# Kernel tuning notes

Measured on AMD Instinct MI355X. Metric: run time of the kernel, lower is better.

Reference implementation:

```python
import math
import jax, jax.numpy as jnp
from jax import lax
import numpy as np

D_MODEL = 1024
BATCH = 4
SEQ = 8192
DEPTH = 2
DEC_BATCH = 8
DEC_SEQ = 32
PAST_LEN = 2048

CHUNK = 64
N_MEM = 256
Q_BLOCK = 128
EPS = 1e-6
N_EVEN = (DEPTH + 1) // 2
N_ODD = DEPTH // 2
H_A = 4
DK_A = 128
DV_A = 128
W_A = H_A * DV_A
H_B = 4
DK_B = 64
DV_B = 2 * DK_B
W_B = H_B * DV_B
H_X = 4
DH_X = 128
W_X = H_X * DH_X
W_C = D_MODEL
CONV_W = 31
ALIBI_SLOPES = tuple(2.0 ** (-8.0 * (h + 1) / H_B) for h in range(H_B))
SPLIT_EVEN = (H_A * DK_A, H_A * DK_A, W_A, W_A, W_A, H_A, H_A, 2 * H_B * DK_B, 2 * H_B * DK_B, W_B, W_B, W_X, W_X)
N_IN_EVEN = sum(SPLIT_EVEN)
SPLIT_ODD = (W_C, W_C, W_C, W_X, W_X)
N_IN_ODD = sum(SPLIT_ODD)


def lambda_init(layer):
    return 0.8 - 0.6 * math.exp(-0.3 * layer)


def rmsnorm(x, g):
    xf = x.astype(jnp.float32)
    y = xf * lax.rsqrt(jnp.mean(xf * xf, axis=-1, keepdims=True) + EPS)
    return (y * g.astype(jnp.float32)).astype(x.dtype)


def layernorm(x, g, b):
    xf = x.astype(jnp.float32)
    mu = jnp.mean(xf, axis=-1, keepdims=True)
    var = jnp.mean(jnp.square(xf - mu), axis=-1, keepdims=True)
    y = (xf - mu) * lax.rsqrt(var + EPS) * g.astype(jnp.float32) + b.astype(jnp.float32)
    return y.astype(x.dtype)


def split_cols(y, sizes):
    idx = [int(i) for i in np.cumsum(sizes)[:-1]]
    return jnp.split(y, idx, axis=-1)


def mlstm_chunk(state, inp):
    C0, n0, m0 = state
    q, k, v, ig, lf = inp
    L = q.shape[1]
    b = jnp.cumsum(lf, axis=1).transpose(0, 2, 1)
    it = ig.transpose(0, 2, 1)
    causal = jnp.tril(jnp.ones((L, L), dtype=bool))
    logw = jnp.where(causal, b[..., :, None] - b[..., None, :] + it[..., None, :], -jnp.inf)
    g = b + m0[..., None]
    m = jnp.maximum(g, jnp.max(logw, axis=-1))
    w_intra = jnp.exp(logw - m[..., None])
    w_inter = jnp.exp(g - m)
    s = jnp.einsum('blhd,bshd->bhls', q, k) * w_intra
    num = w_inter[..., None] * jnp.einsum('blhd,bhde->bhle', q, C0) + jnp.einsum('bhls,bshe->bhle', s, v)
    den = w_inter * jnp.einsum('blhd,bhd->bhl', q, n0) + jnp.sum(s, axis=-1)
    h = num / jnp.maximum(jnp.abs(den), jnp.exp(-m))[..., None]
    m_last = m[..., -1]
    decay = jnp.exp(g[..., -1] - m_last)
    w_end = jnp.exp(b[..., -1:] - b + it - m_last[..., None])
    C1 = decay[..., None, None] * C0 + jnp.einsum('bhs,bshd,bshe->bhde', w_end, k, v)
    n1 = decay[..., None] * n0 + jnp.einsum('bhs,bshd->bhd', w_end, k)
    return (C1, n1, m_last), h.transpose(0, 2, 1, 3)


def diff_attn_core(q, k, v, qpos, kpos, lam):
    s = jnp.einsum('bqhcd,bkhcd->bhcqk', q, k).astype(jnp.float32) * (DK_B ** -0.5)
    slopes = jnp.array(ALIBI_SLOPES, dtype=jnp.float32)
    dist = jnp.abs(qpos[:, None] - kpos[None, :]).astype(jnp.float32)
    s = s - slopes[:, None, None, None] * dist
    visible = (kpos // CHUNK)[None, :] <= (qpos // CHUNK)[:, None]
    s = jnp.where(visible, s, -jnp.inf)
    p = jax.nn.softmax(s, axis=-1)
    w = p[:, :, 0] - lam * p[:, :, 1]
    return jnp.einsum('bhqk,bkhd->bqhd', w.astype(v.dtype), v)


def diff_attn_prompt(q, k, v, lam):
    bsz, S = q.shape[0], q.shape[1]
    nb = S // Q_BLOCK
    qb = q.reshape(bsz, nb, Q_BLOCK, H_B, 2, DK_B).swapaxes(0, 1)
    kpos = jnp.arange(S)

    def block(args):
        qblk, j = args
        qpos = j * Q_BLOCK + jnp.arange(Q_BLOCK)
        return diff_attn_core(qblk, k, v, qpos, kpos, lam)

    o = lax.map(block, (qb, jnp.arange(nb)))
    return o.swapaxes(0, 1).reshape(bsz, S, H_B, DV_B)


def memory_kv(mem, g, w_kv, kg):
    bsz, M = mem.shape[0], mem.shape[1]
    kv = rmsnorm(mem, g) @ w_kv
    k, v = jnp.split(kv, 2, axis=-1)
    k = rmsnorm(k.reshape(bsz, M, H_X, DH_X), kg)
    return k, v.reshape(bsz, M, H_X, DH_X)


def cross_attn(q, mem_k, mem_v):
    bsz, L = q.shape[0], q.shape[1]
    s = jnp.einsum('blhd,bmhd->bhlm', q, mem_k.astype(q.dtype)).astype(jnp.float32) * (DH_X ** -0.5)
    p = jax.nn.softmax(s, axis=-1).astype(mem_v.dtype)
    return jnp.einsum('bhlm,bmhd->blhd', p, mem_v).reshape(bsz, L, W_X)


def even_layer(x, mem_k, mem_v, hist, norm_g, w_in, b_ig, b_fg, mlstm_g, qn_g, kn_g,
               lq1, lk1, lq2, lk2, subln_g, w_out, xq_g, lam_init):
    f32 = jnp.float32
    bsz, L = x.shape[0], x.shape[1]
    y = rmsnorm(x, norm_g) @ w_in
    aq, ak, av, ao, az, ai, af, bq, bk, bv, bz, xq, xz = split_cols(y, SPLIT_EVEN)
    qa = aq.reshape(bsz, L, H_A, DK_A).astype(f32)
    ka = ak.reshape(bsz, L, H_A, DK_A).astype(f32) * (DK_A ** -0.5)
    va = av.reshape(bsz, L, H_A, DV_A).astype(f32)
    ig = ai.astype(f32) + b_ig.astype(f32)
    lf = jax.nn.log_sigmoid(af.astype(f32) + b_fg.astype(f32))
    qb = rmsnorm(bq.reshape(bsz, L, H_B, 2, DK_B), qn_g)
    kb = rmsnorm(bk.reshape(bsz, L, H_B, 2, DK_B), kn_g)
    vb = bv.reshape(bsz, L, H_B, DV_B)
    lam = (jnp.exp(jnp.sum(lq1.astype(f32) * lk1.astype(f32)))
           - jnp.exp(jnp.sum(lq2.astype(f32) * lk2.astype(f32))) + lam_init)
    if hist is None:
        state0 = (jnp.zeros((bsz, H_A, DK_A, DV_A), f32), jnp.zeros((bsz, H_A, DK_A), f32),
                  jnp.zeros((bsz, H_A), f32))
        n_chunks = L // CHUNK

        def to_chunks(a):
            return a.reshape(bsz, n_chunks, CHUNK, *a.shape[2:]).swapaxes(0, 1)

        state1, ha = lax.scan(mlstm_chunk, state0, tuple(to_chunks(a) for a in (qa, ka, va, ig, lf)))
        ha = ha.swapaxes(0, 1).reshape(bsz, L, H_A, DV_A)
        ob = diff_attn_prompt(qb, kb, vb, lam)
    else:
        k_past, v_past, C0, n0, m0 = hist
        state1, ha = mlstm_chunk((C0.astype(f32), n0.astype(f32), m0.astype(f32)), (qa, ka, va, ig, lf))
        P = k_past.shape[1]
        k_all = jnp.concatenate([k_past.reshape(bsz, P, H_B, 2, DK_B).astype(kb.dtype), kb], axis=1)
        v_all = jnp.concatenate([v_past.astype(vb.dtype), vb], axis=1)
        ob = diff_attn_core(qb, k_all, v_all, P + jnp.arange(L), jnp.arange(P + L), lam)
    oa = rmsnorm(ha, mlstm_g) * jax.nn.sigmoid(ao.astype(f32)).reshape(bsz, L, H_A, DV_A)
    ob = rmsnorm(ob, subln_g) * (1.0 - lam_init)
    ox = cross_attn(rmsnorm(xq.reshape(bsz, L, H_X, DH_X), xq_g), mem_k, mem_v)
    mixed = jnp.concatenate([
        oa.reshape(bsz, L, W_A).astype(x.dtype) * jax.nn.silu(az),
        ob.reshape(bsz, L, W_B) * jax.nn.silu(bz),
        ox.astype(x.dtype) * jax.nn.silu(xz)], axis=-1)
    C1, n1, m1 = state1
    return x + mixed @ w_out, kb.reshape(bsz, L, H_B, 2 * DK_B), vb, C1, n1, m1


def odd_layer(x, mem_k, mem_v, conv_hist, norm_g, w_in, conv_w, conv_b, ln_g, ln_b, w_out, xq_g):
    bsz, L = x.shape[0], x.shape[1]
    y = rmsnorm(x, norm_g) @ w_in
    cu, cg, cz, xq, xz = split_cols(y, SPLIT_ODD)
    u = cu * jax.nn.sigmoid(cg)
    if conv_hist is None:
        u_pad = jnp.pad(u, ((0, 0), (CONV_W - 1, 0), (0, 0)))
    else:
        u_pad = jnp.concatenate([conv_hist.astype(u.dtype), u], axis=1)
    c = lax.conv_general_dilated(u_pad, conv_w.astype(u.dtype)[:, None, :], (1,), 'VALID',
                                 dimension_numbers=('NWC', 'WIO', 'NWC'),
                                 feature_group_count=W_C) + conv_b
    c = jax.nn.silu(layernorm(c, ln_g, ln_b))
    ox = cross_attn(rmsnorm(xq.reshape(bsz, L, H_X, DH_X), xq_g), mem_k, mem_v)
    mixed = jnp.concatenate([c * jax.nn.silu(cz), ox.astype(x.dtype) * jax.nn.silu(xz)], axis=-1)
    return x + mixed @ w_out, u_pad[:, -(CONV_W - 1):]


def setup_inputs(seed: int = 0) -> dict:
    key = jax.random.key(seed)
    keys = iter(jax.random.split(key, 48))

    def nrm(shape, scale):
        return jax.random.normal(next(keys), shape, jnp.float32) * scale

    def gain(shape):
        return 1.0 + nrm(shape, 0.02)

    d_in_a = W_A + W_B + W_X
    d_in_c = W_C + W_X
    return {
        'x_prompt': nrm((BATCH, SEQ, D_MODEL), 1.0),
        'x_sample': nrm((DEC_BATCH, DEC_SEQ, D_MODEL), 1.0),
        'mem_prompt': nrm((BATCH, N_MEM, D_MODEL), 1.0),
        'cache_xk': nrm((DEPTH, DEC_BATCH, N_MEM, H_X, DH_X), 1.0),
        'cache_xv': nrm((DEPTH, DEC_BATCH, N_MEM, H_X, DH_X), 1.0),
        'cache_k': nrm((N_EVEN, DEC_BATCH, PAST_LEN, H_B, 2 * DK_B), 1.0),
        'cache_v': nrm((N_EVEN, DEC_BATCH, PAST_LEN, H_B, DV_B), 1.0),
        'state_C': nrm((N_EVEN, DEC_BATCH, H_A, DK_A, DV_A), 0.5),
        'state_n': nrm((N_EVEN, DEC_BATCH, H_A, DK_A), 0.3),
        'state_m': nrm((N_EVEN, DEC_BATCH, H_A), 0.5),
        'state_conv': nrm((N_ODD, DEC_BATCH, CONV_W - 1, W_C), 0.5),
        'norm_g': gain((DEPTH, D_MODEL)),
        'w_in_a': nrm((N_EVEN, D_MODEL, N_IN_EVEN), D_MODEL ** -0.5),
        'b_ig': nrm((N_EVEN, H_A), 0.1),
        'b_fg': jnp.linspace(3.0, 6.0, H_A, dtype=jnp.float32)[None, :] + nrm((N_EVEN, H_A), 0.1),
        'mlstm_norm_g': gain((N_EVEN, H_A, DV_A)),
        'qn_g': gain((N_EVEN, DK_B)),
        'kn_g': gain((N_EVEN, DK_B)),
        'lam_q1': nrm((N_EVEN, DK_B), 0.1),
        'lam_k1': nrm((N_EVEN, DK_B), 0.1),
        'lam_q2': nrm((N_EVEN, DK_B), 0.1),
        'lam_k2': nrm((N_EVEN, DK_B), 0.1),
        'subln_g': gain((N_EVEN, DV_B)),
        'w_out_a': nrm((N_EVEN, d_in_a, D_MODEL), d_in_a ** -0.5),
        'w_in_c': nrm((N_ODD, D_MODEL, N_IN_ODD), D_MODEL ** -0.5),
        'conv_w': nrm((N_ODD, CONV_W, W_C), CONV_W ** -0.5),
        'conv_b': nrm((N_ODD, W_C), 0.02),
        'conv_ln_g': gain((N_ODD, W_C)),
# ... rest of the reference not shown
```

## Files before the change

kernel.hip:

```cpp
#include <hip/hip_runtime.h>
#include <hip/hip_cooperative_groups.h>
#include <stdint.h>
#include <stdio.h>
namespace cg = cooperative_groups;

typedef unsigned short u16;
using bf16x8 = __attribute__((ext_vector_type(8))) short;
using f32x4  = __attribute__((ext_vector_type(4))) float;
using f32x16 = __attribute__((ext_vector_type(16))) float;
using u32x4  = __attribute__((ext_vector_type(4))) unsigned;
using u32x2  = __attribute__((ext_vector_type(2))) unsigned;
#define LAS __attribute__((address_space(3)))
#define DEVI __device__ __forceinline__

constexpr int NTOKP = 32768, NTOKS = 256, NTOK = 33024;
constexpr int SEQ = 8192, LSAMP = 32, PAST = 2048, SKP = 2112;
constexpr size_t SEG = (size_t)NTOK * 512;
constexpr int NPAD_A = 5760;
constexpr float EPS = 1e-6f;
constexpr float LOG2E = 1.4426950408889634f;
constexpr size_t O_YP = 0, O_PXK = 33816576, O_PXV = 34865152, O_PK = 35913728, O_PV = 52690944,
  O_PC = 69468160, O_PN = 69730304, O_PM = 69732352, O_PCONV = 69732368, O_SK = 69855248, O_SV = 69986320,
  O_SC = 70117392, O_SN = 70641680, O_SM = 70645776, O_SCONV = 70645808;

// ... 3 lines not shown
  const float* in[34];
  float* out;
  u16 *WtInA, *WtOutA, *WtInC, *WtOutC, *WtMem;
  u16 *xb, *memb;
  u16 *Qa, *Ka, *KaT, *VaT, *Ga, *Qb, *Kb, *VbT, *Gb, *Qx, *Gx;
  u16 *Ks, *VsT, *XK, *XVT, *C0sT;
  float *rs0, *ssq1, *rsmem, *gates, *tabA, *tabB, *mtab, *nhat, *nstate, *kmaxp;
};

DEVI unsigned cvtpk(float lo, float hi) { unsigned r; asm volatile("v_cvt_pk_bf16_f32 %0, %1, %2" : "=v"(r) : "v"(lo), "v"(hi)); return r; }
DEVI float bflo(unsigned u) { return __uint_as_float(u << 16); }
DEVI float bfhi(unsigned u) { return __uint_as_float(u & 0xffff0000u); }
DEVI float bf2f(u16 h) { return __uint_as_float(((unsigned)h) << 16); }
DEVI u16 f2bf(float f) { return (u16)(cvtpk(f, 0.f) & 0xffffu); }
DEVI float sigmoidf_(float x) { return 1.f / (1.f + __expf(-x)); }
DEVI float siluf_(float x) { return x / (1.f + __expf(-x)); }
DEVI float logsigmoidf_(float x) { return fminf(x, 0.f) - log1pf(__expf(-fabsf(x))); }
DEVI float wsum(float v) { for (int o = 32; o; o >>= 1) v += __shfl_xor(v, o); return v; }
DEVI float wmax(float v) { for (int o = 32; o; o >>= 1) v = fmaxf(v, __shfl_xor(v, o)); return v; }
DEVI int pi32(int r) { return (r & ~12) | ((r & 4) << 1) | ((r & 8) >> 1); }
DEVI int klocal(int reg, int h) { return (reg & 3) + 4 * ((reg >> 2) & 1) + 8 * h + 16 * (reg >> 3); }
DEVI int crow(int reg, int h) { return (reg & 3) + 8 * (reg >> 2) + 4 * h; }
DEVI bf16x8 ldg8(const u16* p) { return *reinterpret_cast<const bf16x8*>(p); }
DEVI f32x16 mfma32(bf16x8 a, bf16x8 b, f32x16 c) { return __builtin_amdgcn_mfma_f32_32x32x16_bf16(a, b, c, 0, 0, 0); }
DEVI bf16x8 pack8(const f32x16& x, int s) {
  u32x4 w = {cvtpk(x[8 * s + 0], x[8 * s + 1]), cvtpk(x[8 * s + 2], x[8 * s + 3]), cvtpk(x[8 * s + 4], x[8 * s + 5]), cvtpk(x[8 * s + 6], x[8 * s + 7])};
  return *reinterpret_cast<bf16x8*>(&w);
}
DEVI void lds_barrier() { asm volatile("s_waitcnt lgkmcnt(0)" ::: "memory"); __builtin_amdgcn_s_barrier(); asm volatile("" ::: "memory"); }
DEVI void glds16(const void* g, LAS void* l) { __builtin_amdgcn_global_load_lds((const unsigned*)g, (LAS unsigned*)l, 16, 0, 0); }

template <class F>
DEVI void wtrans(u16* dst, const float* src, const float* g, int K, int Npad, int ldn, F srccol, int gtid, int gsz) {
  const int total = Npad * (K / 32);
  for (int i = gtid; i < total; i += gsz) {
    const int n = i % Npad, kb = i / Npad;
    const int sc = srccol(n);
    float v[32];
#pragma unroll
    for (int j = 0; j < 32; ++j) v[j] = (sc >= 0) ? src[(size_t)(kb * 32 + j) * ldn + sc] : 0.f;
    if (g) {
#pragma unroll
      for (int j = 0; j < 32; ++j) v[j] *= g[kb * 32 + j];
    }
#pragma unroll
    for (int q = 0; q < 4; ++q) {
      u32x4 w = {cvtpk(v[8 * q + 0], v[8 * q + 1]), cvtpk(v[8 * q + 2], v[8 * q + 3]), cvtpk(v[8 * q + 4], v[8 * q + 5]), cvtpk(v[8 * q + 6], v[8 * q + 7])};
      *reinterpret_cast<u32x4*>(dst + (size_t)n * K + kb * 32 + q * 8) = w;
    }
  }
}

DEVI int srccol_in_a(int n) {
  const int t = n >> 7, c = n & 127;
  if (t < 12) return n;
  if (t < 20) { const int j = t - 12; return c < 64 ? 1536 + 64 * j + c : 2048 + 64 * j + (c - 64); }
  if (t < 44) return 2568 + (t - 20) * 128 + c;
  if (t == 44) return c < 8 ? 2560 + c : -1;
  return -1;
}
DEVI int srccol_in_c(int n) {
  const int t = n >> 7, c = n & 127;
  if (t < 16) return c < 64 ? 64 * t + c : 1024 + 64 * t + (c - 64);
  return n;
}

DEVI void phase_prep(const Params& p) {
  const int tid = threadIdx.x, lane = tid & 63;
  const int gtid = blockIdx.x * 256 + tid, gsz = gridDim.x * 256;
  const int gwave = gtid >> 6, nwaves = gsz >> 6;
  wtrans(p.WtInA, p.in[12], p.in[11], 1024, NPAD_A, 5640, [](int n) { return srccol_in_a(n); }, gtid, gsz);
  wtrans(p.WtOutA, p.in[23], nullptr, 1536, 1024, 1024, [](int n) { return n; }, gtid, gsz);
  wtrans(p.WtInC, p.in[24], p.in[11] + 1024, 1024, 4096, 4096, [](int n) { return srccol_in_c(n); }, gtid, gsz);
  wtrans(p.WtOutC, p.in[29], nullptr, 1536, 1024, 1024, [](int n) { return n; }, gtid, gsz);
  for (int l = 0; l < 2; ++l)
    wtrans(p.WtMem + (size_t)l * 1024 * 1024, p.in[31] + (size_t)l * 1024 * 1024, p.in[30] + l * 1024, 1024, 1024, 1024,
           [](int n) { return n; }, gtid, gsz);
  for (int row0 = gwave; row0 < NTOK + 1024; row0 += 4 * nwaves) {
    float4 v[4][4];
    const float* xr[4];
#pragma unroll
    for (int u = 0; u < 4; ++u) {
      const int row = min(row0 + u * nwaves, NTOK + 1023);
      xr[u] = row < NTOKP ? p.in[0] + (size_t)row * 1024 : (row < NTOK ? p.in[1] + (size_t)(row - NTOKP) * 1024 : p.in[2] + (size_t)(row - NTOK) * 1024);
    }
#pragma unroll
    for (int u = 0; u < 4; ++u)
#pragma unroll
      for (int i = 0; i < 4; ++i) v[u][i] = reinterpret_cast<const float4*>(xr[u])[lane + 64 * i];
#pragma unroll
    for (int u = 0; u < 4; ++u) {
      const int row = row0 + u * nwaves;
      float ss = 0.f;
#pragma unroll
      for (int i = 0; i < 4; ++i) ss += v[u][i].x * v[u][i].x + v[u][i].y * v[u][i].y + v[u][i].z * v[u][i].z + v[u][i].w * v[u][i].w;
      ss = wsum(ss);
      if (row < NTOK + 1024) {
        u16* dst = row < NTOK ? p.xb + (size_t)row * 1024 : p.memb + (size_t)(row - NTOK) * 1024;
        float* rsd = row < NTOK ? p.rs0 + row : p.rsmem + (row - NTOK);
        if (lane == 0) *rsd = rsqrtf(ss * (1.f / 1024.f) + EPS);
#pragma unroll
        for (int i = 0; i < 4; ++i) { u32x2 w = {cvtpk(v[u][i].x, v[u][i].y), cvtpk(v[u][i].z, v[u][i].w)}; reinterpret_cast<u32x2*>(dst)[lane + 64 * i] = w; }
      }
    }
  }
  float km0 = 0.f, km1 = 0.f, km2 = 0.f;
  for (int i0 = gtid; i0 < 8 * PAST * 64; i0 += 4 * gsz) {
    float4 a[4], c[4];
#pragma unroll
    for (int u = 0; u < 4; ++u) {
      const int i = i0 + u * gsz;
      const int c8 = i & 63, pp = (i >> 6) & (PAST - 1), b = (i >> 17) & 7;
      const float4* sp = reinterpret_cast<const float4*>(p.in[5] + ((size_t)(b * PAST + pp) * 512 + c8 * 8));
      a[u] = sp[0]; c[u] = sp[1];
    }
#pragma unroll
    for (int u = 0; u < 4; ++u) {
      const int i = i0 + u * gsz;
      if (i < 8 * PAST * 64) {
        const int c8 = i & 63, pp = (i >> 6) & (PAST - 1), b = i >> 17;
        u32x4 w = {cvtpk(a[u].x, a[u].y), cvtpk(a[u].z, a[u].w), cvtpk(c[u].x, c[u].y), cvtpk(c[u].z, c[u].w)};
        *reinterpret_cast<u32x4*>(p.Ks + ((size_t)(b * SKP + pp) * 512 + c8 * 8)) = w;
        float ss = a[u].x * a[u].x + a[u].y * a[u].y + a[u].z * a[u].z + a[u].w * a[u].w + c[u].x * c[u].x + c[u].y * c[u].y + c[u].z * c[u].z + c[u].w * c[u].w;
        ss += __shfl_xor(ss, 1); ss += __shfl_xor(ss, 2); ss += __shfl_xor(ss, 4);
        km0 = fmaxf(km0, ss);
      }
    }
  }
  for (int i0 = gtid; i0 < 8 * 4 * 256 * 128; i0 += 2 * gsz) {
    float v[2][8];
#pragma unroll
    for (int u = 0; u < 2; ++u) {
      const int i = (i0 + u * gsz) & (8 * 4 * 256 * 128 - 1);
      const int dv = i & 127, p8 = (i >> 7) & 255, h = (i >> 15) & 3, b = i >> 17;
#pragma unroll
      for (int j = 0; j < 8; ++j) v[u][j] = p.in[6][((size_t)(b * PAST + p8 * 8 + j) * 4 + h) * 128 + dv];
    }
#pragma unroll
    for (int u = 0; u < 2; ++u) {
      const int i = i0 + u * gsz;
      if (i < 8 * 4 * 256 * 128) {
        const int dv = i & 127, p8 = (i >> 7) & 255, h = (i >> 15) & 3, b = i >> 17;
        u32x4 w = {cvtpk(v[u][0], v[u][1]), cvtpk(v[u][2], v[u][3]), cvtpk(v[u][4], v[u][5]), cvtpk(v[u][6], v[u][7])};
        *reinterpret_cast<u32x4*>(p.VsT + ((size_t)((b * 4 + h) * 128 + dv) * SKP + p8 * 8)) = w;
      }
    }
  }
  for (int i = gtid; i < 4096 * 4; i += gsz) {
    u32x4 z = {0, 0, 0, 0};
    *reinterpret_cast<u32x4*>(p.VsT + ((size_t)(i >> 2) * SKP + 2080 + (i & 3) * 8)) = z;
  }
  for (int i = gtid; i < 8 * 32 * 64; i += gsz) {
    u32x4 z = {0, 0, 0, 0};
    const int c8 = i & 63, r = (i >> 6) & 31, b = i >> 11;
    *reinterpret_cast<u32x4*>(p.Ks + ((size_t)(b * SKP + 2080 + r) * 512 + c8 * 8)) = z;
  }
  for (int i = gtid; i < 2 * 8 * 256 * 64; i += gsz) {
    const int c8 = i & 63, m = (i >> 6) & 255, b = (i >> 14) & 7, l = i >> 17;
    const float4* s = reinterpret_cast<const float4*>(p.in[3] + ((size_t)((l * 8 + b) * 256 + m) * 512 + c8 * 8));
    const float4 a = s[0], c = s[1];
    u32x4 w = {cvtpk(a.x, a.y), cvtpk(a.z, a.w), cvtpk(c.x, c.y), cvtpk(c.z, c.w)};
    *reinterpret_cast<u32x4*>(p.XK + ((size_t)((l * 12 + 4 + b) * 256 + m) * 512 + c8 * 8)) = w;
    float ss = a.x * a.x + a.y * a.y + a.z * a.z + a.w * a.w + c.x * c.x + c.y * c.y + c.z * c.z + c.w * c.w;
    ss += __shfl_xor(ss, 1); ss += __shfl_xor(ss, 2); ss += __shfl_xor(ss, 4); ss += __shfl_xor(ss, 8);
    if (l == 0) km1 = fmaxf(km1, ss); else km2 = fmaxf(km2, ss);
  }
  for (int i = gtid; i < 2 * 8 * 4 * 32 * 128; i += gsz) {
    const int dv = i & 127, m8 = (i >> 7) & 31, h = (i >> 12) & 3, b = (i >> 14) & 7, l = i >> 17;
    float v[8];
#pragma unroll
    for (int j = 0; j < 8; ++j) v[j] = p.in[4][((size_t)((l * 8 + b) * 256 + m8 * 8 + j) * 4 + h) * 128 + dv];
    u32x4 w = {cvtpk(v[0], v[1]), cvtpk(v[2], v[3]), cvtpk(v[4], v[5]), cvtpk(v[6], v[7])};
// ... 58 lines not shown
#pragma unroll
    for (int j = 0; j < 4; ++j) {
      const int r = wr * 64 + m * 16 + fq * 4 + j;
      float s = 1.f;
      if (mode == 1) s = rowscale[brow + r];
      else if (mode == 2) s = rsqrtf(rowscale[brow + r] * (1.f / 1024.f) + EPS);
#pragma unroll
      for (int n = 0; n < 4; ++n) Cs[r * 132 + wc * 64 + n * 16 + fr] = acc[m][n][j] * s;
    }
  __syncthreads();
}

DEVI void st_bf8(u16* dst, const float (&v)[8]) {
  u32x4 w = {cvtpk(v[0], v[1]), cvtpk(v[2], v[3]), cvtpk(v[4], v[5]), cvtpk(v[6], v[7])};
  *reinterpret_cast<u32x4*>(dst) = w;
}
DEVI void st_f8(float* dst, const float (&v)[8]) {
  reinterpret_cast<float4*>(dst)[0] = float4{v[0], v[1], v[2], v[3]};
  reinterpret_cast<float4*>(dst)[1] = float4{v[4], v[5], v[6], v[7]};
}
DEVI void store_transposed(LAS char* lds, u16* dst, size_t ldt, float scale) {
  const LAS float* Cs = (const LAS float*)lds;
  const int c = threadIdx.x & 127, rh = (threadIdx.x >> 7) * 64;
#pragma unroll
  for (int it = 0; it < 8; ++it) {
    const int r0 = rh + it * 8;
    float v[8];
#pragma unroll
    for (int j = 0; j < 8; ++j) v[j] = Cs[(r0 + j) * 132 + c] * scale;
    st_bf8(dst + (size_t)c * ldt + r0, v);
  }
}

DEVI void epi_in_a(const Params& p, LAS char* lds, int brow, int n) {
  const LAS float* Cs = (const LAS float*)lds;
  const int tid = threadIdx.x, cgp = tid & 15, c0 = cgp * 8;
  const bool samp = brow >= NTOKP;
  const int seg = n >> 2, hd = n & 3;
  if (n >= 4 && n < 12) {
    u16* base = (n < 8 ? p.KaT : p.VaT);
    const float sc = (n < 8 ? 0.08838834764831845f : 1.f);
    if (!samp) { const int b = brow >> 13, t0 = brow & 8191; store_transposed(lds, base + ((size_t)(b * 4 + hd) * 128) * SEQ + t0, SEQ, sc); }
    else {
      const int c = tid & 127, rh = (tid >> 7) * 64;
#pragma unroll
      for (int it = 0; it < 8; ++it) {
        const int r0 = rh + it * 8; const int bs = ((brow - NTOKP) + r0) >> 5, t0 = r0 & 31;
        float v[8];
#pragma unroll
        for (int j = 0; j < 8; ++j) v[j] = Cs[(r0 + j) * 132 + c] * sc;
        st_bf8(base + (size_t)NTOKP * 512 + ((size_t)(bs * 4 + hd) * 128 + c) * 32 + t0, v);
      }
    }
  }
  if (seg == 7) {
    if (!samp) { const int b = brow >> 13, t0 = brow & 8191; store_transposed(lds, p.VbT + ((size_t)(b * 4 + hd) * 128) * SEQ + t0, SEQ, 1.f); }
    else {
      const int c = tid & 127, rh = (tid >> 7) * 64;
#pragma unroll
      for (int it = 0; it < 8; ++it) {
        const int r0 = rh + it * 8; const int bs = ((brow - NTOKP) + r0) >> 5, t0 = r0 & 31;
        float v[8];
#pragma unroll
        for (int j = 0; j < 8; ++j) v[j] = Cs[(r0 + j) * 132 + c];
        st_bf8(p.VsT + ((size_t)(bs * 4 + hd) * 128 + c) * SKP + PAST + t0, v);
      }
    }
  }
  float gn[8];
  {
    const float* gp = nullptr;
    if (n >= 20 && n < 24) gp = p.in[16] + (c0 & 63);
    else if (n >= 24 && n < 28) gp = p.in[17] + (c0 & 63);
    else if (n >= 36 && n < 40) gp = p.in[32] + c0;
    else if (n == 44) gp = (cgp == 0) ? nullptr : nullptr;
#pragma unroll
    for (int j = 0; j < 8; ++j) gn[j] = gp ? gp[j] : 0.f;
    if (n == 44) {
#pragma unroll
      for (int j = 0; j < 4; ++j) { gn[j] = p.in[13][j]; gn[4 + j] = p.in[14][j]; }
    }
  }
#pragma unroll 4
  for (int it = 0; it < 8; ++it) {
    const int r = it * 16 + (tid >> 4);
    const size_t grow = (size_t)brow + r;
    float v[8];
#pragma unroll
    for (int j = 0; j < 8; ++j) v[j] = Cs[r * 132 + c0 + j];
    if (n < 4) { st_bf8(p.Qa + grow * 512 + hd * 128 + c0, v); }
    else if (n < 8) {
#pragma unroll
      for (int j = 0; j < 8; ++j) v[j] *= 0.08838834764831845f;
      st_bf8(p.Ka + grow * 512 + hd * 128 + c0, v);
    }
    else if (n < 12) {   }
    else if (n < 20) {
      if (cgp < 8) {
        float g[8];
#pragma unroll
        for (int j = 0; j < 8; ++j) g[j] = sigmoidf_(v[j]) * siluf_(Cs[r * 132 + 64 + c0 + j]);
        st_bf8(p.Ga + grow * 512 + (n - 12) * 64 + c0, g);
      }
    }
    else if (n < 28) {
      float ss = 0.f;
#pragma unroll
      for (int j = 0; j < 8; ++j) ss += v[j] * v[j];
      ss += __shfl_xor(ss, 1); ss += __shfl_xor(ss, 2); ss += __shfl_xor(ss, 4);
      const float rs = rsqrtf(ss * (1.f / 64.f) + EPS);
      const float* g = gn;
      if (n < 24) {
#pragma unroll
        for (int j = 0; j < 8; ++j) v[j] = v[j] * rs * g[j] * (0.125f * LOG2E);
        st_bf8(p.Qb + grow * 512 + hd * 128 + c0, v);
// ... 14 lines not shown
    }
    else if (n < 36) {
#pragma unroll
      for (int j = 0; j < 8; ++j) v[j] = siluf_(v[j]);
      st_bf8(p.Gb + grow * 512 + hd * 128 + c0, v);
    }
    else if (n < 40) {
      float ss = 0.f;
#pragma unroll
      for (int j = 0; j < 8; ++j) ss += v[j] * v[j];
      ss += __shfl_xor(ss, 1); ss += __shfl_xor(ss, 2); ss += __shfl_xor(ss, 4); ss += __shfl_xor(ss, 8);
      const float rs = rsqrtf(ss * (1.f / 128.f) + EPS);
      const float* g = gn;
#pragma unroll
      for (int j = 0; j < 8; ++j) v[j] = v[j] * rs * g[j] * (0.08838834764831845f * LOG2E);
      st_bf8(p.Qx + grow * 512 + hd * 128 + c0, v);
    }
    else if (n < 44) {
#pragma unroll
      for (int j = 0; j < 8; ++j) v[j] = siluf_(v[j]);
      st_bf8(p.Gx + grow * 512 + hd * 128 + c0, v);
    }
    else {
      if (cgp == 0) {
        float g[8];
#pragma unroll
        for (int j = 0; j < 4; ++j) { g[j] = v[j] + gn[j]; g[4 + j] = logsigmoidf_(v[4 + j] + gn[4 + j]); }
        st_f8(p.gates + grow * 8, g);
      }
    }
  }
}

DEVI void epi_mem(const Params& p, LAS char* lds, int l, int brow, int n) {
  const LAS float* Cs = (const LAS float*)lds;
  const int tid = threadIdx.x, cgp = tid & 15, c0 = cgp * 8;
  const int hd = n & 3;
  if (n >= 4) {
    const int b = brow >> 8, m0 = brow & 255;
    store_transposed(lds, p.XVT + ((size_t)((l * 12 + b) * 4 + hd) * 128) * 256 + m0, 256, 1.f);
  }
  float gk[8];
#pragma unroll
  for (int j = 0; j < 8; ++j) gk[j] = p.in[33][l * 128 + c0 + j];
#pragma unroll 4
  for (int it = 0; it < 8; ++it) {
    const int r = it * 16 + (tid >> 4);
    const size_t grow = (size_t)brow + r;
    float v[8];
#pragma unroll
    for (int j = 0; j < 8; ++j) v[j] = Cs[r * 132 + c0 + j];
    if (n < 4) {
      float ss = 0.f;
#pragma unroll
      for (int j = 0; j < 8; ++j) ss += v[j] * v[j];
      ss += __shfl_xor(ss, 1); ss += __shfl_xor(ss, 2); ss += __shfl_xor(ss, 4); ss += __shfl_xor(ss, 8);
      const float rs = rsqrtf(ss * (1.f / 128.f) + EPS);
      const float* g = gk;
#pragma unroll
      for (int j = 0; j < 8; ++j) v[j] = v[j] * rs * g[j];
      st_f8(p.out + O_PXK + ((size_t)l * 1024 + grow) * 512 + hd * 128 + c0, v);
      const int b = (int)grow >> 8, m = (int)grow & 255;
      st_bf8(p.XK + ((size_t)((l * 12 + b) * 256 + m)) * 512 + hd * 128 + c0, v);
    } else {
      st_f8(p.out + O_PXV + ((size_t)l * 1024 + grow) * 512 + hd * 128 + c0, v);
    }
  }
}

DEVI void load_resid(const Params& p, int layer, int brow, int n, float4 (&ra)[8], float4 (&rb)[8]) {
  const int tid = threadIdx.x, c0 = (tid & 15) * 8;
#pragma unroll
  for (int it = 0; it < 8; ++it) {
    const size_t grow = (size_t)brow + it * 16 + (tid >> 4);
    const float* res;
    if (layer == 0) res = (grow < NTOKP ? p.in[0] + grow * 1024 : p.in[1] + (grow - NTOKP) * 1024) + n * 128 + c0;
    else res = p.out + grow * 1024 + n * 128 + c0;
    ra[it] = reinterpret_cast<const float4*>(res)[0]; rb[it] = reinterpret_cast<const float4*>(res)[1];
  }
}
DEVI void epi_out(const Params& p, LAS char* lds, int layer, int brow, int n, const float4 (&ra)[8], const float4 (&rb)[8]) {
  const LAS float* Cs = (const LAS float*)lds;
  const int tid = threadIdx.x, cgp = tid & 15, c0 = cgp * 8;
#pragma unroll
  for (int q = 0; q < 8; ++q) {
    const int r = q * 16 + (tid >> 4);
    const size_t grow = (size_t)brow + r;
    float v[8];
#pragma unroll
    for (int j = 0; j < 8; ++j) v[j] = Cs[r * 132 + c0 + j];
    v[0] += ra[q].x; v[1] += ra[q].y; v[2] += ra[q].z; v[3] += ra[q].w; v[4] += rb[q].x; v[5] += rb[q].y; v[6] += rb[q].z; v[7] += rb[q].w;
    st_f8(p.out + grow * 1024 + n * 128 + c0, v);
    if (layer == 0) {
      st_bf8(p.xb + grow * 1024 + n * 128 + c0, v);
      float ss = 0.f;
#pragma unroll
      for (int j = 0; j < 8; ++j) ss += v[j] * v[j];
      ss += __shfl_xor(ss, 1); ss += __shfl_xor(ss, 2); ss += __shfl_xor(ss, 4); ss += __shfl_xor(ss, 8);
      if (cgp == 0) atomicAdd(p.ssq1 + grow, ss);
    }
  }
}

DEVI void epi_in_c(const Params& p, LAS char* lds, int brow, int n) {
  const LAS float* Cs = (const LAS float*)lds;
  const int tid = threadIdx.x, cgp = tid & 15, c0 = cgp * 8;
  u16* U = p.Qa;
  u16* Gc = p.KaT;
  float gx[8];
#pragma unroll
  for (int j = 0; j < 8; ++j) gx[j] = p.in[32][128 + c0 + j];
#pragma unroll 4
  for (int it = 0; it < 8; ++it) {
    const int r = it * 16 + (tid >> 4);
    const size_t grow = (size_t)brow + r;
    float v[8];
#pragma unroll
    for (int j = 0; j < 8; ++j) v[j] = Cs[r * 132 + c0 + j];
    if (n < 16) {
      if (cgp < 8) {
        float u[8];
#pragma unroll
        for (int j = 0; j < 8; ++j) u[j] = v[j] * sigmoidf_(Cs[r * 132 + 64 + c0 + j]);
        st_bf8(U + grow * 1024 + n * 64 + c0, u);
        if (grow < NTOKP) { const int t = (int)grow & 8191, b = (int)grow >> 13; if (t >= SEQ - 30) st_f8(p.out + O_PCONV + ((size_t)(b * 30 + t - (SEQ - 30))) * 1024 + n * 64 + c0, u); }
        else { const int sr = (int)grow - NTOKP, t = sr & 31, b = sr >> 5; if (t >= 2) st_f8(p.out + O_SCONV + ((size_t)(b * 30 + t - 2)) * 1024 + n * 64 + c0, u); }
      }
    } else if (n < 24) {
#pragma unroll
      for (int j = 0; j < 8; ++j) v[j] = siluf_(v[j]);
      st_bf8(Gc + grow * 1024 + (n - 16) * 128 + c0, v);
    } else if (n < 28) {
      float ss = 0.f;
#pragma unroll
      for (int j = 0; j < 8; ++j) ss += v[j] * v[j];
      ss += __shfl_xor(ss, 1); ss += __shfl_xor(ss, 2); ss += __shfl_xor(ss, 4); ss += __shfl_xor(ss, 8);
      const float rs = rsqrtf(ss * (1.f / 128.f) + EPS);
      const float* g = gx;
#pragma unroll
      for (int j = 0; j < 8; ++j) v[j] = v[j] * rs * g[j] * (0.08838834764831845f * LOG2E);
      st_bf8(p.Qx + grow * 512 + (n - 24) * 128 + c0, v);
    } else {
#pragma unroll
      for (int j = 0; j < 8; ++j) v[j] = siluf_(v[j]);
// ... 91 lines not shown
      const int row = 32 * (2 * (i & 1) + wr) + crow(e, h);
      const float s = scaled ? RS[128 * (i >> 1) + row] : 1.f;
#pragma unroll
      for (int jj = 0; jj < 2; ++jj) Cs[row * 132 + 32 * (2 * jj + wc) + r] = acc[i][jj][e] * s;
    }
  }
}

DEVI void gemm_tile_run(const Params& p, LAS char* lds, int which, int aux, int mt, int n, f32x16 (&acc)[4][2]) {
  const int brow = mt * 256, bcol = n * 128;
  const float* rsc = nullptr; int mode = 0;
  if (which == 0) { gemm_core(lds, p.xb, p.xb, p.xb, 1024, 1024, 1024, 1024, p.WtInA, 1024, brow, bcol, acc); rsc = p.rs0; mode = 1; }
  else if (which == 1) gemm_core(lds, p.Ga, p.Gb, p.Gx, 512, 512, 512, 512, p.WtOutA, 1536, brow, bcol, acc);
  else if (which == 2) { gemm_core(lds, p.xb, p.xb, p.xb, 1024, 1024, 1024, 1024, p.WtInC, 1024, brow, bcol, acc); rsc = p.ssq1; mode = 2; }
  else if (which == 3) gemm_core(lds, p.KaT, p.KaT + 512, p.Gx, 1024, 1024, 512, 512, p.WtOutC, 1536, brow, bcol, acc);
  else { gemm_core(lds, p.memb, p.memb, p.memb, 1024, 1024, 1024, 1024, p.WtMem + (size_t)aux * 1024 * 1024, 1024, brow, bcol, acc); rsc = p.rsmem; mode = 1; }
  lds_barrier();
  if (mode) {
    float sc = rsc[brow + threadIdx.x];
    if (mode == 2) sc = rsqrtf(sc * (1.f / 1024.f) + EPS);
    ((LAS float*)(lds + 135168))[threadIdx.x] = sc;
    lds_barrier();
  }
  if (which == 1 || which == 3) {
    float4 ra0[8], rb0[8], ra1[8], rb1[8];
    load_resid(p, which == 1 ? 0 : 1, brow, n, ra0, rb0);
    load_resid(p, which == 1 ? 0 : 1, brow + 128, n, ra1, rb1);
    stage_all(lds, acc, false);
    lds_barrier();
    epi_out(p, lds, which == 1 ? 0 : 1, brow, n, ra0, rb0);
    epi_out(p, lds + 67584, which == 1 ? 0 : 1, brow + 128, n, ra1, rb1);
    return;
  }
  stage_all(lds, acc, mode != 0);
  lds_barrier();
#pragma unroll 1
  for (int sub = 0; sub < 2; ++sub) {
    LAS char* cs = lds + sub * 67584;
    const int sr = brow + 128 * sub;
    if (which == 0) epi_in_a(p, cs, sr, n);
    else if (which == 2) epi_in_c(p, cs, sr, n);
    else epi_mem(p, cs, aux, sr, n);
  }
}

template <int which>
DEVI void phase_gemm(const Params& p, LAS char* lds) {
  constexpr int nN = (which == 0 ? 45 : (which == 2 ? 32 : 8));
  constexpr int ntiles = 128 * nN;
  const int G = gridDim.x;
  const int xcd = blockIdx.x & 7, lb = blockIdx.x >> 3, slots = G >> 3;
  f32x16 acc[4][2];
  int round = 0, t_extra = blockIdx.x, t_mem = G - 1 - (int)blockIdx.x;
  if (which == 0 && G == 256) {
    const int idx = (xcd >= 4) ? lb * 4 + (xcd - 4) : 1 << 20;
    t_extra = idx < 45 ? idx : 1 << 20;
    t_mem = (idx >= 45 && idx < 109) ? idx - 45 : 1 << 20;
  }
  bool main_done = false;
  for (;;) {
    int mt, n;
    if (!main_done) {
      const int q = lb + slots * round; ++round;
      const int L = 32 * (xcd + 8 * (q >> 5)) + (q & 31);
      if (L >= ntiles) { main_done = true; continue; }
      const int mg = L / (4 * nN), rem = L - mg * 4 * nN;
      n = rem >> 2; mt = mg * 4 + (rem & 3);
    } else {
      if (t_extra >= nN) break;
      mt = 128; n = t_extra; t_extra += G;
    }
    gemm_tile_run(p, lds, which, 0, mt, n, acc);
  }
  if (which == 0) {
    for (int t = t_mem; t < 64; t += G) gemm_tile_run(p, lds, 4, t >> 5, (t >> 3) & 3, t & 7, acc);
// ... 143 lines not shown
      const float a1 = O0[et][4 * g + 1] * rs * sv[q].y * bfhi(gt[q][0]);
      const float a2 = O0[et][4 * g + 2] * rs * sv[q].z * bflo(gt[q][1]);
      const float a3 = O0[et][4 * g + 3] * rs * sv[q].w * bfhi(gt[q][1]);
      u32x2 o = {cvtpk(a0, a1), cvtpk(a2, a3)};
      *reinterpret_cast<u32x2*>(grow + e0) = o;
    }
  }
}

DEVI float max_abs64(const float* g, int n, int lane) { float v = 0.f; for (int i = lane; i < n; i += 64) v = fmaxf(v, fabsf(g[i])); return wmax(v); }

DEVI float scan_add(float v, int lane) { for (int o = 1; o < 64; o <<= 1) { const float t = __shfl_up(v, o); if (lane >= o) v += t; } return v; }
DEVI float scan_max(float v, int lane) { for (int o = 1; o < 64; o <<= 1) { const float t = __shfl_up(v, o); if (lane >= o) v = fmaxf(v, t); } return v; }
DEVI float bfe(const bf16x8& v, int j) { return __uint_as_float(((unsigned)(u16)v[j]) << 16); }

template <int NT>
DEVI void mlstm_local(LAS char* lds, const float* gates, int hd, const u16* KT, const u16* VT, int ldt,
                            f32x16 (&acc)[4], float& nh, float& bL, float& amax) {
  const int tid = threadIdx.x, lane = tid & 63, w = tid >> 6, r = lane & 31, h = lane >> 5;
  constexpr int L = 32 * NT;
  const float lf = lane < L ? gates[lane * 8 + 4 + hd] : 0.f;
  const float ig = lane < L ? gates[lane * 8 + hd] : -INFINITY;
  const float b = scan_add(lf, lane);
  const float a = ig - b;
  amax = wmax(a);
  bL = __shfl(b, L - 1);
  LAS float* wt = (LAS float*)(lds + 4096) + w * 64;
  wt[lane] = __expf(a - amax);
#pragma unroll
  for (int e = 0; e < 4; ++e)
#pragma unroll
    for (int i = 0; i < 16; ++i) acc[e][i] = 0.f;
  nh = 0.f;
#pragma unroll
  for (int ks = 0; ks < 2 * NT; ++ks) {
    const bf16x8 kf = ldg8(KT + (size_t)(32 * w + r) * ldt + 16 * ks + 8 * h);
    float wv[8];
#pragma unroll
    for (int j = 0; j < 8; ++j) { wv[j] = wt[16 * ks + 8 * h + j]; nh += bfe(kf, j) * wv[j]; }
#pragma unroll
    for (int et = 0; et < 4; ++et) {
      const bf16x8 vf = ldg8(VT + (size_t)(32 * et + r) * ldt + 16 * ks + 8 * h);
      u32x4 sv = {cvtpk(bfe(vf, 0) * wv[0], bfe(vf, 1) * wv[1]), cvtpk(bfe(vf, 2) * wv[2], bfe(vf, 3) * wv[3]),
                  cvtpk(bfe(vf, 4) * wv[4], bfe(vf, 5) * wv[5]), cvtpk(bfe(vf, 6) * wv[6], bfe(vf, 7) * wv[7])};
      acc[et] = mfma32(kf, *reinterpret_cast<bf16x8*>(&sv), acc[et]);
    }
  }
  nh += __shfl_xor(nh, 32);
}

template <int NT>
DEVI void mlstm_out(LAS char* lds, const float* gates, int hd, const u16* Qg, const u16* Kg, const u16* VT, int ldv,
                          const u16* CT, const float* n0, float m0, const float* mg, u16* G) {
  const int tid = threadIdx.x, lane = tid & 63, w = tid >> 6, r = lane & 31, h = lane >> 5;
  constexpr int L = 32 * NT;
  const float lf = lane < L ? gates[lane * 8 + 4 + hd] : 0.f;
  const float ig = lane < L ? gates[lane * 8 + hd] : -INFINITY;
  const float b = scan_add(lf, lane);
  const float a = ig - b;
  const float Mrow = fmaxf(m0, scan_max(a, lane));
  const float mt = b + Mrow;
  LAS float* at = (LAS float*)lds + w * 64;
  LAS float* red = (LAS float*)(lds + 1024);
  at[lane] = a;
  const int prow = pi32(r);
#pragma unroll 1
  for (int tt = 0; tt < NT; ++tt) {
    const int t = 32 * tt + r;
    const float Mrow_t = __shfl(Mrow, t), mt_t = __shfl(mt, t);
    const float winter = __expf(m0 - Mrow_t);
    bf16x8 qf[8];
    float qn = 0.f;
#pragma unroll
    for (int i = 0; i < 8; ++i) {
      qf[i] = ldg8(Qg + (size_t)t * 512 + 16 * i + 8 * h);
      const float4 na = *reinterpret_cast<const float4*>(n0 + 16 * i + 8 * h), nb = *reinterpret_cast<const float4*>(n0 + 16 * i + 8 * h + 4);
      qn += bfe(qf[i], 0) * na.x + bfe(qf[i], 1) * na.y + bfe(qf[i], 2) * na.z + bfe(qf[i], 3) * na.w
          + bfe(qf[i], 4) * nb.x + bfe(qf[i], 5) * nb.y + bfe(qf[i], 6) * nb.z + bfe(qf[i], 7) * nb.w;
    }
    qn += __shfl_xor(qn, 32);
    f32x16 H;
#pragma unroll
    for (int i = 0; i < 16; ++i) H[i] = 0.f;
#pragma unroll
    for (int ks = 0; ks < 8; ++ks) H = mfma32(ldg8(CT + (size_t)(32 * w + r) * 128 + 16 * ks + 8 * h), qf[ks], H);
#pragma unroll
    for (int i = 0; i < 16; ++i) H[i] *= winter;
    float dsum = 0.f;
    for (int st = 0; st <= tt; ++st) {
      f32x16 S;
#pragma unroll
      for (int i = 0; i < 16; ++i) S[i] = 0.f;
#pragma unroll
      for (int ks = 0; ks < 8; ++ks) S = mfma32(ldg8(Kg + (size_t)(32 * st + prow) * 512 + 16 * ks + 8 * h), qf[ks], S);
#pragma unroll
      for (int i = 0; i < 16; ++i) {
        const int s = 32 * st + klocal(i, h);
        const float wg = (s <= t) ? __expf(at[s] - Mrow_t) : 0.f;
        S[i] *= wg; dsum += S[i];
      }
#pragma unroll
      for (int sp = 0; sp < 2; ++sp)
        H = mfma32(ldg8(VT + (size_t)(32 * w + r) * ldv + 32 * st + 16 * sp + 8 * h), pack8(S, sp), H);
    }
    dsum += __shfl_xor(dsum, 32);
    const float den = winter * qn + dsum;
    const float inv = 1.f / fmaxf(fabsf(den), __expf(-mt_t));
    float ss = 0.f;
#pragma unroll
    for (int i = 0; i < 16; ++i) { H[i] *= inv; ss += H[i] * H[i]; }
    ss += __shfl_xor(ss, 32);
    if (h == 0) red[w * 64 + t] = ss;
    lds_barrier();
    const float tot = red[t] + red[64 + t] + red[128 + t] + red[192 + t];
    const float rs = rsqrtf(tot * (1.f / 128.f) + EPS);
    u16* grow = G + (size_t)t * 512;
    u32x2 gt[4]; float4 mv[4];
#pragma unroll
    for (int g = 0; g < 4; ++g) {
      const int e0 = 32 * w + 8 * g + 4 * h;
      gt[g] = *reinterpret_cast<const u32x2*>(grow + e0);
      mv[g] = *reinterpret_cast<const float4*>(mg + e0);
    }
#pragma unroll
    for (int g = 0; g < 4; ++g) {
      const int e0 = 32 * w + 8 * g + 4 * h;
      u32x2 o = {cvtpk(H[4 * g + 0] * rs * mv[g].x * bflo(gt[g][0]), H[4 * g + 1] * rs * mv[g].y * bfhi(gt[g][0])),
                 cvtpk(H[4 * g + 2] * rs * mv[g].z * bflo(gt[g][1]), H[4 * g + 3] * rs * mv[g].w * bfhi(gt[g][1]))};
      *reinterpret_cast<u32x2*>(grow + e0) = o;
    }
    lds_barrier();
  }
}

DEVI void m1_item(const Params& p, LAS char* lds, int item) {
  const int tid = threadIdx.x, lane = tid & 63, w = tid >> 6, r = lane & 31, h = lane >> 5;
// ... 403 lines not shown
```

Baseline: 2.842 ms.

## Batch global loads ahead of compute in prep and mLSTM phases

Widens the per-thread work in the weight transpose, RMS-norm and V-cache conversion loops so each thread issues more independent global loads before consuming them. It also hoists the per-column gain-vector loads out of the GEMM epilogues into one place before staging. In the mLSTM state-update and output routines it preloads all K/V/C fragments into registers before the MFMA chain, fully unrolling the causal chunk loop with a guard. The aim is more memory-level parallelism and less load latency on the MFMA path, at the cost of higher register pressure and possibly lower occupancy or spills.

New measurement: 2.824 ms. About the same (-0.7%).

```diff
diff --git a/kernel.hip b/kernel.hip
--- a/kernel.hip
+++ b/kernel.hip
@@ -59,21 +59,21 @@
 
 template <class F>
 DEVI void wtrans(u16* dst, const float* src, const float* g, int K, int Npad, int ldn, F srccol, int gtid, int gsz) {
-  const int total = Npad * (K / 32);
+  const int total = Npad * (K / 64);
   for (int i = gtid; i < total; i += gsz) {
     const int n = i % Npad, kb = i / Npad;
     const int sc = srccol(n);
-    float v[32];
-#pragma unroll
-    for (int j = 0; j < 32; ++j) v[j] = (sc >= 0) ? src[(size_t)(kb * 32 + j) * ldn + sc] : 0.f;
+    float v[64];
+#pragma unroll
+    for (int j = 0; j < 64; ++j) v[j] = (sc >= 0) ? src[(size_t)(kb * 64 + j) * ldn + sc] : 0.f;
     if (g) {
 #pragma unroll
-      for (int j = 0; j < 32; ++j) v[j] *= g[kb * 32 + j];
-    }
-#pragma unroll
-    for (int q = 0; q < 4; ++q) {
+      for (int j = 0; j < 64; ++j) v[j] *= g[kb * 64 + j];
+    }
+#pragma unroll
+    for (int q = 0; q < 8; ++q) {
       u32x4 w = {cvtpk(v[8 * q + 0], v[8 * q + 1]), cvtpk(v[8 * q + 2], v[8 * q + 3]), cvtpk(v[8 * q + 4], v[8 * q + 5]), cvtpk(v[8 * q + 6], v[8 * q + 7])};
-      *reinterpret_cast<u32x4*>(dst + (size_t)n * K + kb * 32 + q * 8) = w;
+      *reinterpret_cast<u32x4*>(dst + (size_t)n * K + kb * 64 + q * 8) = w;
     }
   }
 }
@@ -103,20 +103,20 @@
   for (int l = 0; l < 2; ++l)
     wtrans(p.WtMem + (size_t)l * 1024 * 1024, p.in[31] + (size_t)l * 1024 * 1024, p.in[30] + l * 1024, 1024, 1024, 1024,
            [](int n) { return n; }, gtid, gsz);
-  for (int row0 = gwave; row0 < NTOK + 1024; row0 += 4 * nwaves) {
-    float4 v[4][4];
-    const float* xr[4];
-#pragma unroll
-    for (int u = 0; u < 4; ++u) {
+  for (int row0 = gwave; row0 < NTOK + 1024; row0 += 8 * nwaves) {
+    float4 v[8][4];
+    const float* xr[8];
+#pragma unroll
+    for (int u = 0; u < 8; ++u) {
       const int row = min(row0 + u * nwaves, NTOK + 1023);
       xr[u] = row < NTOKP ? p.in[0] + (size_t)row * 1024 : (row < NTOK ? p.in[1] + (size_t)(row - NTOKP) * 1024 : p.in[2] + (size_t)(row - NTOK) * 1024);
     }
 #pragma unroll
-    for (int u = 0; u < 4; ++u)
+    for (int u = 0; u < 8; ++u)
 #pragma unroll
       for (int i = 0; i < 4; ++i) v[u][i] = reinterpret_cast<const float4*>(xr[u])[lane + 64 * i];
 #pragma unroll
-    for (int u = 0; u < 4; ++u) {
+    for (int u = 0; u < 8; ++u) {
       const int row = row0 + u * nwaves;
       float ss = 0.f;
 #pragma unroll
@@ -154,17 +154,17 @@
       }
     }
   }
-  for (int i0 = gtid; i0 < 8 * 4 * 256 * 128; i0 += 2 * gsz) {
-    float v[2][8];
-#pragma unroll
-    for (int u = 0; u < 2; ++u) {
+  for (int i0 = gtid; i0 < 8 * 4 * 256 * 128; i0 += 4 * gsz) {
+    float v[4][8];
+#pragma unroll
+    for (int u = 0; u < 4; ++u) {
       const int i = (i0 + u * gsz) & (8 * 4 * 256 * 128 - 1);
       const int dv = i & 127, p8 = (i >> 7) & 255, h = (i >> 15) & 3, b = i >> 17;
 #pragma unroll
       for (int j = 0; j < 8; ++j) v[u][j] = p.in[6][((size_t)(b * PAST + p8 * 8 + j) * 4 + h) * 128 + dv];
     }
 #pragma unroll
-    for (int u = 0; u < 2; ++u) {
+    for (int u = 0; u < 4; ++u) {
       const int i = i0 + u * gsz;
       if (i < 8 * 4 * 256 * 128) {
         const int dv = i & 127, p8 = (i >> 7) & 255, h = (i >> 15) & 3, b = i >> 17;
@@ -289,7 +289,7 @@
   }
 }
 
-DEVI void epi_in_a(const Params& p, LAS char* lds, int brow, int n) {
+DEVI void epi_in_a(const Params& p, LAS char* lds, int brow, int n, const float (&gn)[8]) {
   const LAS float* Cs = (const LAS float*)lds;
   const int tid = threadIdx.x, cgp = tid & 15, c0 = cgp * 8;
   const bool samp = brow >= NTOKP;
@@ -324,20 +324,6 @@
       }
     }
   }
-  float gn[8];
-  {
-    const float* gp = nullptr;
-    if (n >= 20 && n < 24) gp = p.in[16] + (c0 & 63);
-    else if (n >= 24 && n < 28) gp = p.in[17] + (c0 & 63);
-    else if (n >= 36 && n < 40) gp = p.in[32] + c0;
-    else if (n == 44) gp = (cgp == 0) ? nullptr : nullptr;
-#pragma unroll
-    for (int j = 0; j < 8; ++j) gn[j] = gp ? gp[j] : 0.f;
-    if (n == 44) {
-#pragma unroll
-      for (int j = 0; j < 4; ++j) { gn[j] = p.in[13][j]; gn[4 + j] = p.in[14][j]; }
-    }
-  }
 #pragma unroll 4
   for (int it = 0; it < 8; ++it) {
     const int r = it * 16 + (tid >> 4);
@@ -418,7 +404,7 @@
   }
 }
 
-DEVI void epi_mem(const Params& p, LAS char* lds, int l, int brow, int n) {
+DEVI void epi_mem(const Params& p, LAS char* lds, int l, int brow, int n, const float (&gk)[8]) {
   const LAS float* Cs = (const LAS float*)lds;
   const int tid = threadIdx.x, cgp = tid & 15, c0 = cgp * 8;
   const int hd = n & 3;
@@ -426,9 +412,6 @@
     const int b = brow >> 8, m0 = brow & 255;
     store_transposed(lds, p.XVT + ((size_t)((l * 12 + b) * 4 + hd) * 128) * 256 + m0, 256, 1.f);
   }
-  float gk[8];
-#pragma unroll
-  for (int j = 0; j < 8; ++j) gk[j] = p.in[33][l * 128 + c0 + j];
 #pragma unroll 4
   for (int it = 0; it < 8; ++it) {
     const int r = it * 16 + (tid >> 4);
@@ -488,14 +471,11 @@
   }
 }
 
-DEVI void epi_in_c(const Params& p, LAS char* lds, int brow, int n) {
+DEVI void epi_in_c(const Params& p, LAS char* lds, int brow, int n, const float (&gx)[8]) {
   const LAS float* Cs = (const LAS float*)lds;
   const int tid = threadIdx.x, cgp = tid & 15, c0 = cgp * 8;
   u16* U = p.Qa;
   u16* Gc = p.KaT;
-  float gx[8];
-#pragma unroll
-  for (int j = 0; j < 8; ++j) gx[j] = p.in[32][128 + c0 + j];
 #pragma unroll 4
   for (int it = 0; it < 8; ++it) {
     const int r = it * 16 + (tid >> 4);
@@ -653,15 +633,32 @@
     epi_out(p, lds + 67584, which == 1 ? 0 : 1, brow + 128, n, ra1, rb1);
     return;
   }
+  float gpre[8];
+  {
+    const int c0 = (threadIdx.x & 15) * 8;
+    const float* gp = nullptr;
+    if (which == 0) {
+      if (n >= 20 && n < 24) gp = p.in[16] + (c0 & 63);
+      else if (n >= 24 && n < 28) gp = p.in[17] + (c0 & 63);
+      else if (n >= 36 && n < 40) gp = p.in[32] + c0;
+    } else if (which == 2) gp = p.in[32] + 128 + c0;
+    else gp = p.in[33] + aux * 128 + c0;
+#pragma unroll
+    for (int j = 0; j < 8; ++j) gpre[j] = gp ? gp[j] : 0.f;
+    if (which == 0 && n == 44) {
+#pragma unroll
+      for (int j = 0; j < 4; ++j) { gpre[j] = p.in[13][j]; gpre[4 + j] = p.in[14][j]; }
+    }
+  }
   stage_all(lds, acc, mode != 0);
   lds_barrier();
 #pragma unroll 1
   for (int sub = 0; sub < 2; ++sub) {
     LAS char* cs = lds + sub * 67584;
     const int sr = brow + 128 * sub;
-    if (which == 0) epi_in_a(p, cs, sr, n);
-    else if (which == 2) epi_in_c(p, cs, sr, n);
-    else epi_mem(p, cs, aux, sr, n);
+    if (which == 0) epi_in_a(p, cs, sr, n, gpre);
+    else if (which == 2) epi_in_c(p, cs, sr, n, gpre);
+    else epi_mem(p, cs, aux, sr, n, gpre);
   }
 }
 
@@ -871,15 +868,22 @@
 #pragma unroll
     for (int i = 0; i < 16; ++i) acc[e][i] = 0.f;
   nh = 0.f;
+  bf16x8 kfa[2 * NT], vfa[2 * NT][4];
 #pragma unroll
   for (int ks = 0; ks < 2 * NT; ++ks) {
-    const bf16x8 kf = ldg8(KT + (size_t)(32 * w + r) * ldt + 16 * ks + 8 * h);
+    kfa[ks] = ldg8(KT + (size_t)(32 * w + r) * ldt + 16 * ks + 8 * h);
+#pragma unroll
+    for (int et = 0; et < 4; ++et) vfa[ks][et] = ldg8(VT + (size_t)(32 * et + r) * ldt + 16 * ks + 8 * h);
+  }
+#pragma unroll
+  for (int ks = 0; ks < 2 * NT; ++ks) {
+    const bf16x8 kf = kfa[ks];
     float wv[8];
 #pragma unroll
     for (int j = 0; j < 8; ++j) { wv[j] = wt[16 * ks + 8 * h + j]; nh += bfe(kf, j) * wv[j]; }
 #pragma unroll
     for (int et = 0; et < 4; ++et) {
-      const bf16x8 vf = ldg8(VT + (size_t)(32 * et + r) * ldt + 16 * ks + 8 * h);
+      const bf16x8 vf = vfa[ks][et];
       u32x4 sv = {cvtpk(bfe(vf, 0) * wv[0], bfe(vf, 1) * wv[1]), cvtpk(bfe(vf, 2) * wv[2], bfe(vf, 3) * wv[3]),
                   cvtpk(bfe(vf, 4) * wv[4], bfe(vf, 5) * wv[5]), cvtpk(bfe(vf, 6) * wv[6], bfe(vf, 7) * wv[7])};
       acc[et] = mfma32(kf, *reinterpret_cast<bf16x8*>(&sv), acc[et]);
@@ -908,39 +912,54 @@
     const int t = 32 * tt + r;
     const float Mrow_t = __shfl(Mrow, t), mt_t = __shfl(mt, t);
     const float winter = __expf(m0 - Mrow_t);
-    bf16x8 qf[8];
-    float qn = 0.f;
+    bf16x8 qf[8], cfa[8], kfa[NT][8], vfa[NT][2];
+    float4 na[8], nb[8];
 #pragma unroll
     for (int i = 0; i < 8; ++i) {
       qf[i] = ldg8(Qg + (size_t)t * 512 + 16 * i + 8 * h);
-      const float4 na = *reinterpret_cast<const float4*>(n0 + 16 * i + 8 * h), nb = *reinterpret_cast<const float4*>(n0 + 16 * i + 8 * h + 4);
-      qn += bfe(qf[i], 0) * na.x + bfe(qf[i], 1) * na.y + bfe(qf[i], 2) * na.z + bfe(qf[i], 3) * na.w
-          + bfe(qf[i], 4) * nb.x + bfe(qf[i], 5) * nb.y + bfe(qf[i], 6) * nb.z + bfe(qf[i], 7) * nb.w;
+      na[i] = *reinterpret_cast<const float4*>(n0 + 16 * i + 8 * h); nb[i] = *reinterpret_cast<const float4*>(n0 + 16 * i + 8 * h + 4);
+      cfa[i] = ldg8(CT + (size_t)(32 * w + r) * 128 + 16 * i + 8 * h);
+    }
+#pragma unroll
+    for (int st = 0; st < NT; ++st) {
+      const int sc = st <= tt ? st : tt;
+#pragma unroll
+      for (int ks = 0; ks < 8; ++ks) kfa[st][ks] = ldg8(Kg + (size_t)(32 * sc + prow) * 512 + 16 * ks + 8 * h);
+#pragma unroll
+      for (int sp = 0; sp < 2; ++sp) vfa[st][sp] = ldg8(VT + (size_t)(32 * w + r) * ldv + 32 * sc + 16 * sp + 8 * h);
+    }
+    float qn = 0.f;
+#pragma unroll
+    for (int i = 0; i < 8; ++i) {
+      qn += bfe(qf[i], 0) * na[i].x + bfe(qf[i], 1) * na[i].y + bfe(qf[i], 2) * na[i].z + bfe(qf[i], 3) * na[i].w
+          + bfe(qf[i], 4) * nb[i].x + bfe(qf[i], 5) * nb[i].y + bfe(qf[i], 6) * nb[i].z + bfe(qf[i], 7) * nb[i].w;
     }
     qn += __shfl_xor(qn, 32);
     f32x16 H;
 #pragma unroll
     for (int i = 0; i < 16; ++i) H[i] = 0.f;
 #pragma unroll
-    for (int ks = 0; ks < 8; ++ks) H = mfma32(ldg8(CT + (size_t)(32 * w + r) * 128 + 16 * ks + 8 * h), qf[ks], H);
+    for (int ks = 0; ks < 8; ++ks) H = mfma32(cfa[ks], qf[ks], H);
 #pragma unroll
     for (int i = 0; i < 16; ++i) H[i] *= winter;
     float dsum = 0.f;
-    for (int st = 0; st <= tt; ++st) {
-      f32x16 S;
-#pragma unroll
-      for (int i = 0; i < 16; ++i) S[i] = 0.f;
-#pragma unroll
-      for (int ks = 0; ks < 8; ++ks) S = mfma32(ldg8(Kg + (size_t)(32 * st + prow) * 512 + 16 * ks + 8 * h), qf[ks], S);
-#pragma unroll
-      for (int i = 0; i < 16; ++i) {
-        const int s = 32 * st + klocal(i, h);
-        const float wg = (s <= t) ? __expf(at[s] - Mrow_t) : 0.f;
-        S[i] *= wg; dsum += S[i];
-      }
-#pragma unroll
-      for (int sp = 0; sp < 2; ++sp)
-        H = mfma32(ldg8(VT + (size_t)(32 * w + r) * ldv + 32 * st + 16 * sp + 8 * h), pack8(S, sp), H);
+#pragma unroll
+    for (int st = 0; st < NT; ++st) {
+      if (st <= tt) {
+        f32x16 S;
+#pragma unroll
+        for (int i = 0; i < 16; ++i) S[i] = 0.f;
+#pragma unroll
+        for (int ks = 0; ks < 8; ++ks) S = mfma32(kfa[st][ks], qf[ks], S);
+#pragma unroll
+        for (int i = 0; i < 16; ++i) {
+          const int s_ = 32 * st + klocal(i, h);
+          const float wg = (s_ <= t) ? __expf(at[s_] - Mrow_t) : 0.f;
+          S[i] *= wg; dsum += S[i];
+        }
+#pragma unroll
+        for (int sp = 0; sp < 2; ++sp) H = mfma32(vfa[st][sp], pack8(S, sp), H);
+      }
     }
     dsum += __shfl_xor(dsum, 32);
     const float den = winter * qn + dsum;
```
